# Kernel optimization log

Measured on AMD Instinct MI355X. Metric: run time of the kernel, lower is better.

The kernel has to match this reference:

```python
"""Hybrid decoder trunk: RWKV-7 time-mixing layers followed by MLA layers that share one latent K/V (YOCO-style),
each layer wrapped in a Conformer macaron pair of half-step SwiGLU FFNs, pre-RMSNorm, final RMSNorm.

Inputs:  x (BATCH, SEQ, D_MODEL) float32, positions (BATCH, SEQ) int32, plus all learned parameters.
Output:  (BATCH, SEQ, D_MODEL).
"""
import jax, jax.numpy as jnp
from jax import lax

D_MODEL = 1024
BATCH = 8
SEQ = 4096
DEPTH = 2

N_A_LAYERS = DEPTH // 2
N_B_LAYERS = DEPTH - N_A_LAYERS

RWKV_HEAD_SIZE = 64
RWKV_HEADS = D_MODEL // RWKV_HEAD_SIZE
DECAY_LORA = 64
AAA_LORA = 64
GATE_LORA = 128
GN_EPS = 64e-5

MLA_HEADS = 8
QK_NOPE_DIM = 128
QK_ROPE_DIM = 64
V_HEAD_DIM = 128
Q_LORA_RANK = 512
KV_LORA_RANK = 256
ROPE_THETA = 10000.0
Q_BLOCK = 128
MAX_POS_OFFSET = 2048

D_FF = 2816
RMS_EPS = 1e-6


def rmsnorm(x, g):
    xf = x.astype(jnp.float32)
    y = xf * lax.rsqrt(jnp.mean(xf * xf, axis=-1, keepdims=True) + RMS_EPS)
    return (y * g.astype(jnp.float32)).astype(x.dtype)


def swiglu(x, w_gate, w_up, w_down):
    return (jax.nn.silu(x @ w_gate) * (x @ w_up)) @ w_down


def rope_tables(positions):
    inv_freq = ROPE_THETA ** (-jnp.arange(0, QK_ROPE_DIM, 2, dtype=jnp.float32) / QK_ROPE_DIM)
    ang = positions.astype(jnp.float32)[..., None] * inv_freq
    return jnp.cos(ang), jnp.sin(ang)


def apply_rope(x, cos, sin):
    half = x.shape[-1] // 2
    xf = x.astype(jnp.float32)
    x1, x2 = xf[..., :half], xf[..., half:]
    return jnp.concatenate([x1 * cos - x2 * sin, x2 * cos + x1 * sin], axis=-1).astype(x.dtype)


def wkv7_scan(r, decay, k, v, kk, a):
    B, S, H, N = r.shape

    def step(state, inp):
        r_t, w_t, k_t, v_t, kk_t, a_t = inp
        sa = jnp.einsum("bhvk,bhk->bhv", state, kk_t)
        state = (state * w_t[:, :, None, :]
                 - sa[..., None] * (kk_t * a_t)[:, :, None, :]
                 + v_t[..., None] * k_t[:, :, None, :])
        y_t = jnp.einsum("bhvk,bhk->bhv", state, r_t)
        return state, y_t

    xs = tuple(jnp.moveaxis(t, 1, 0) for t in (r, decay, k, v, kk, a))
    state0 = jnp.zeros((B, H, N, N), jnp.float32)
    _, ys = lax.scan(step, state0, xs)
    return jnp.moveaxis(ys, 0, 1)


def rwkv7_time_mix(x, mix, w_r, w_k, w_v, w_o, w0, w1, w2, a0, a1, a2, g1, g2, k_k, k_a, r_k, gn_w, gn_b):
    B, S, D = x.shape
    H, N = RWKV_HEADS, RWKV_HEAD_SIZE
    f32 = jnp.float32
    xx = jnp.pad(x, ((0, 0), (1, 0), (0, 0)))[:, :-1] - x
    xr, xw, xk, xv, xa, xg = (x + xx * mix[i] for i in range(6))
    r = xr @ w_r
    k = xk @ w_k
    v = xv @ w_v
    w_log = -jax.nn.softplus(-(w0 + jnp.tanh(xw @ w1) @ w2).astype(f32)) - 0.5
    decay = jnp.exp(-jnp.exp(w_log))
    a = jax.nn.sigmoid((a0 + (xa @ a1) @ a2).astype(f32))
    g = jax.nn.sigmoid(xg @ g1) @ g2
    kk = (k * k_k).astype(f32).reshape(B, S, H, N)
    kk = kk * lax.rsqrt(jnp.maximum(jnp.sum(kk * kk, axis=-1, keepdims=True), 1e-24))
    k = k.astype(f32) * (1.0 + (a - 1.0) * k_a.astype(f32))
    heads = lambda t: t.astype(f32).reshape(B, S, H, N)
    rh, kh, vh = heads(r), heads(k), heads(v)
    y = wkv7_scan(rh, heads(decay), kh, vh, kk, heads(a))
    mu = jnp.mean(y, axis=-1, keepdims=True)
    var = jnp.mean(jnp.square(y - mu), axis=-1, keepdims=True)
    yn = ((y - mu) * lax.rsqrt(var + GN_EPS)).reshape(B, S, D) * gn_w.astype(f32) + gn_b.astype(f32)
    bonus = jnp.sum(rh * kh * r_k.astype(f32), axis=-1, keepdims=True) * vh
    out = (yn + bonus.reshape(B, S, D)).astype(x.dtype) * g
    return out @ w_o


def mla_shared_kv(h, kv_norm_g, w_dkv, kv_latent_g, w_ukv, cos, sin):
    B, S, _ = h.shape
    ckv = rmsnorm(h, kv_norm_g) @ w_dkv
    c, k_rope = ckv[..., :KV_LORA_RANK], ckv[..., KV_LORA_RANK:]
    c = rmsnorm(c, kv_latent_g)
    kv = (c @ w_ukv).reshape(B, S, MLA_HEADS, QK_NOPE_DIM + V_HEAD_DIM)
    k_nope, v = kv[..., :QK_NOPE_DIM], kv[..., QK_NOPE_DIM:]
    k_rope = apply_rope(k_rope, cos, sin)
    return k_nope, k_rope, v


def mla_attention(x, w_dq, q_latent_g, w_uq, w_o, k_nope, k_rope, v, cos, sin):
    B, S, _ = x.shape
    q = (rmsnorm(x @ w_dq, q_latent_g) @ w_uq).reshape(B, S, MLA_HEADS, QK_NOPE_DIM + QK_ROPE_DIM)
    q_nope = q[..., :QK_NOPE_DIM]
    q_rope = apply_rope(q[..., QK_NOPE_DIM:], cos[:, :, None, :], sin[:, :, None, :])
    scale = (QK_NOPE_DIM + QK_ROPE_DIM) ** -0.5
    outs = []
    for start in range(0, S, Q_BLOCK):
        end = start + Q_BLOCK
        s = (jnp.einsum("bqhd,bkhd->bhqk", q_nope[:, start:end], k_nope[:, :end])
             + jnp.einsum("bqhd,bkd->bhqk", q_rope[:, start:end], k_rope[:, :end]))
        s = s.astype(jnp.float32) * scale
        mask = (start + jnp.arange(Q_BLOCK))[:, None] >= jnp.arange(end)[None, :]
        p = jax.nn.softmax(jnp.where(mask, s, -1e30), axis=-1).astype(v.dtype)
        outs.append(jnp.einsum("bhqk,bkhd->bqhd", p, v[:, :end]))
    o = jnp.concatenate(outs, axis=1).reshape(B, S, MLA_HEADS * V_HEAD_DIM)
    return o @ w_o


def setup_inputs(seed: int = 0) -> dict:
    key = jax.random.key(seed)
    k = jax.random.split(key, 40)
    f32 = jnp.float32
    D, H, N = D_MODEL, RWKV_HEADS, RWKV_HEAD_SIZE
    na, nb = N_A_LAYERS, N_B_LAYERS
    nrm = lambda i, shape, scale: jax.random.normal(k[i], shape, f32) * scale
    x = nrm(0, (BATCH, SEQ, D), 1.0)
    positions = (jnp.arange(SEQ, dtype=jnp.int32)[None, :]
                 + jax.random.randint(k[1], (BATCH, 1), 0, MAX_POS_OFFSET, dtype=jnp.int32))
    return {
        "x": x,
        "positions": positions,
        "norm_g": 1.0 + nrm(2, (DEPTH, 3, D), 0.02),
        "ffn_w_gate": nrm(3, (DEPTH, 2, D, D_FF), D ** -0.5),
        "ffn_w_up": nrm(4, (DEPTH, 2, D, D_FF), D ** -0.5),
        "ffn_w_down": nrm(5, (DEPTH, 2, D_FF, D), D_FF ** -0.5),
        "rwkv_mix": jax.random.uniform(k[6], (na, 6, D), f32),
        "rwkv_w_r": nrm(7, (na, D, D), D ** -0.5),
        "rwkv_w_k": nrm(8, (na, D, D), D ** -0.5),
        "rwkv_w_v": nrm(9, (na, D, D), D ** -0.5),
        "rwkv_w_o": nrm(10, (na, D, D), D ** -0.5),
        "rwkv_w0": jax.random.uniform(k[11], (na, D), f32, -3.0, 0.5),
        "rwkv_w1": nrm(12, (na, D, DECAY_LORA), D ** -0.5),
        "rwkv_w2": nrm(13, (na, DECAY_LORA, D), 0.1 * DECAY_LORA ** -0.5),
        "rwkv_a0": nrm(14, (na, D), 0.1),
        "rwkv_a1": nrm(15, (na, D, AAA_LORA), D ** -0.5),
        "rwkv_a2": nrm(16, (na, AAA_LORA, D), 0.1 * AAA_LORA ** -0.5),
        "rwkv_g1": nrm(17, (na, D, GATE_LORA), D ** -0.5),
        "rwkv_g2": nrm(18, (na, GATE_LORA, D), GATE_LORA ** -0.5),
        "rwkv_k_k": 0.85 + nrm(19, (na, D), 0.05),
        "rwkv_k_a": 1.0 + nrm(20, (na, D), 0.05),
        "rwkv_r_k": nrm(21, (na, H, N), 0.1),
        "rwkv_gn_w": 1.0 + nrm(22, (na, D), 0.02),
        "rwkv_gn_b": nrm(23, (na, D), 0.02),
        "kv_norm_g": 1.0 + nrm(24, (D,), 0.02),
        "mla_w_dkv": nrm(25, (D, KV_LORA_RANK + QK_ROPE_DIM), D ** -0.5),
        "mla_kv_latent_g": 1.0 + nrm(26, (KV_LORA_RANK,), 0.02),
        "mla_w_ukv": nrm(27, (KV_LORA_RANK, MLA_HEADS * (QK_NOPE_DIM + V_HEAD_DIM)), KV_LORA_RANK ** -0.5),
        "mla_w_dq": nrm(28, (nb, D, Q_LORA_RANK), D ** -0.5),
        "mla_q_latent_g": 1.0 + nrm(29, (nb, Q_LORA_RANK), 0.02),
        "mla_w_uq": nrm(30, (nb, Q_LORA_RANK, MLA_HEADS * (QK_NOPE_DIM + QK_ROPE_DIM)), Q_LORA_RANK ** -0.5),
        "mla_w_o": nrm(31, (nb, MLA_HEADS * V_HEAD_DIM, D), (MLA_HEADS * V_HEAD_DIM) ** -0.5),
        "final_norm_g": 1.0 + nrm(32, (D,), 0.02),
    }


def reference(x, positions, norm_g, ffn_w_gate, ffn_w_up, ffn_w_down,
              rwkv_mix, rwkv_w_r, rwkv_w_k, rwkv_w_v, rwkv_w_o, rwkv_w0, rwkv_w1, rwkv_w2,
              rwkv_a0, rwkv_a1, rwkv_a2, rwkv_g1, rwkv_g2, rwkv_k_k, rwkv_k_a, rwkv_r_k,
              rwkv_gn_w, rwkv_gn_b, kv_norm_g, mla_w_dkv, mla_kv_latent_g, mla_w_ukv,
              mla_w_dq, mla_q_latent_g, mla_w_uq, mla_w_o, final_norm_g):
    cos, sin = rope_tables(positions)
    h = x
    shared_kv = None
    for layer in range(DEPTH):
        if layer == N_A_LAYERS:
            shared_kv = mla_shared_kv(h, kv_norm_g, mla_w_dkv, mla_kv_latent_g, mla_w_ukv, cos, sin)
        h = h + 0.5 * swiglu(rmsnorm(h, norm_g[layer, 0]),
                             ffn_w_gate[layer, 0], ffn_w_up[layer, 0], ffn_w_down[layer, 0])
        hn = rmsnorm(h, norm_g[layer, 1])
        if layer < N_A_LAYERS:
            i = layer
            h = h + rwkv7_time_mix(hn, rwkv_mix[i], rwkv_w_r[i], rwkv_w_k[i], rwkv_w_v[i], rwkv_w_o[i],
                                   rwkv_w0[i], rwkv_w1[i], rwkv_w2[i], rwkv_a0[i], rwkv_a1[i], rwkv_a2[i],
                                   rwkv_g1[i], rwkv_g2[i], rwkv_k_k[i], rwkv_k_a[i], rwkv_r_k[i],
                                   rwkv_gn_w[i], rwkv_gn_b[i])
        else:
            j = layer - N_A_LAYERS
            k_nope, k_rope, v = shared_kv
            h = h + mla_attention(hn, mla_w_dq[j], mla_q_latent_g[j], mla_w_uq[j], mla_w_o[j],
                                  k_nope, k_rope, v, cos, sin)
        h = h + 0.5 * swiglu(rmsnorm(h, norm_g[layer, 2]),
                             ffn_w_gate[layer, 1], ffn_w_up[layer, 1], ffn_w_down[layer, 1])
    return rmsnorm(h, final_norm_g)
```

## Files before the change

### kernel.hip

```cpp
#include <hip/hip_runtime.h>
#include <hip/hip_cooperative_groups.h>
#include <cstdio>
#include <cstdint>
namespace cg = cooperative_groups;

#define LAS __attribute__((address_space(3)))
typedef unsigned short bf16_t;
typedef short bf16x8 __attribute__((ext_vector_type(8)));
typedef float f32x4 __attribute__((ext_vector_type(4)));
typedef float f32x16 __attribute__((ext_vector_type(16)));
typedef unsigned u32x4 __attribute__((ext_vector_type(4)));
typedef unsigned u32x2 __attribute__((ext_vector_type(2)));
typedef float f32x2 __attribute__((ext_vector_type(2)));

constexpr int T = 32768, D = 1024, FF = 2816, SEQ = 4096, NB = 8;
constexpr float RMS_EPS = 1e-6f, GN_EPS = 64e-5f;
constexpr float LOG2E = 1.4426950408889634f;
constexpr float QSCALE = 0.07216878364870322f * 1.4426950408889634f;

constexpr size_t MiB = 1u << 20;
constexpr size_t WS_SLOTH = MiB / 2;
constexpr size_t WS_SLOTC = WS_SLOTH + 2 * MiB;
constexpr size_t WS_SLOTQ = WS_SLOTC + MiB / 2;
constexpr size_t WS_W = 4 * MiB;
// ... 515 lines not shown
#pragma unroll
        for (int j = 0; j < 4; ++j) gv[j] = *((const f32x4*)g + lane + 64 * j);
        if ((t0 & (SEQ - 1)) == 0) {
#pragma unroll
            for (int j = 0; j < 4; ++j) prev[j] = (f32x4){0.f, 0.f, 0.f, 0.f};
        } else {
            float ss = 0.f;
#pragma unroll
            for (int j = 0; j < 4; ++j) { prev[j] = *((const f32x4*)(h + (size_t)(t0 - 1) * D) + lane + 64 * j); ss += (prev[j][0] * prev[j][0] + prev[j][1] * prev[j][1]) + (prev[j][2] * prev[j][2] + prev[j][3] * prev[j][3]); }
            const float rs = __builtin_amdgcn_rsqf(wave_sum(ss) * (1.0f / 1024.0f) + RMS_EPS);
#pragma unroll
            for (int j = 0; j < 4; ++j) prev[j] = prev[j] * rs * gv[j];
        }
        for (int t = t0; t < t0 + 16; ++t) {
            f32x4 cur[4]; float ss = 0.f;
#pragma unroll
            for (int j = 0; j < 4; ++j) { cur[j] = *((const f32x4*)(h + (size_t)t * D) + lane + 64 * j); ss += (cur[j][0] * cur[j][0] + cur[j][1] * cur[j][1]) + (cur[j][2] * cur[j][2] + cur[j][3] * cur[j][3]); }
            const float rs = __builtin_amdgcn_rsqf(wave_sum(ss) * (1.0f / 1024.0f) + RMS_EPS);
#pragma unroll
            for (int j = 0; j < 4; ++j) {
                const f32x4 hn = cur[j] * rs * gv[j]; const f32x4 xx = prev[j] - hn; prev[j] = hn;
                const f32x4 mr = *((const f32x4*)(mix + 0 * D) + lane + 64 * j), mk = *((const f32x4*)(mix + 2 * D) + lane + 64 * j), mv = *((const f32x4*)(mix + 3 * D) + lane + 64 * j);
                const f32x4 xr = hn + xx * mr, xk = hn + xx * mk, xv = hn + xx * mv;
                u32x2 w;
                w.x = cvt_pk_bf16(xr[0], xr[1]); w.y = cvt_pk_bf16(xr[2], xr[3]); *((u32x2*)(X1 + (size_t)t * 2048) + lane + 64 * j) = w;
                w.x = cvt_pk_bf16(xx[0], xx[1]); w.y = cvt_pk_bf16(xx[2], xx[3]); *((u32x2*)(X1 + (size_t)t * 2048 + 1024) + lane + 64 * j) = w;
                w.x = cvt_pk_bf16(xk[0], xk[1]); w.y = cvt_pk_bf16(xk[2], xk[3]); *((u32x2*)(XK + (size_t)t * D) + lane + 64 * j) = w;
                w.x = cvt_pk_bf16(xv[0], xv[1]); w.y = cvt_pk_bf16(xv[2], xv[3]); *((u32x2*)(XV + (size_t)t * D) + lane + 64 * j) = w;
            }
        }
    }
}

constexpr int TC = 32;
__device__ __forceinline__ void p_scan(const Ctx& F, const Args& a) {
    const bf16_t* Rb = (const bf16_t*)(a.ws + A_R); const bf16_t* Kb = (const bf16_t*)(a.ws + A_KK); const bf16_t* Vb = (const bf16_t*)(a.ws + A_VV);
    const bf16_t* Eb = (const bf16_t*)(a.ws + A_E); const bf16_t* Ab = (const bf16_t*)(a.ws + A_AA); bf16_t* Gb = (bf16_t*)(a.ws + A_G);
    const float* k_k = a.in[19]; const float* k_a = a.in[20]; const float* r_k = a.in[21]; const float* gn_w = a.in[22]; const float* gn_b = a.in[23];
    LAS float* sR = (LAS float*)(F.lds); LAS float* sW = sR + TC * 64; LAS float* sK = sW + TC * 64; LAS float* sV = sK + TC * 64;
    LAS float* sKK = sV + TC * 64; LAS float* sKA = sKK + TC * 64; LAS float* sY = sKA + TC * 64; LAS float* sBo = sY + TC * 64;
    const int tid = fresh_tid(F.wave), lane = tid & 63, wave = __builtin_amdgcn_readfirstlane(tid >> 6);
    const int irow = wave * 8 + (lane >> 3), kseg = (lane & 7) * 8;
    const int ptt = tid >> 4, pc = (tid & 15) * 4;
    for (int unit0 = F.vcu; unit0 < 2 * NB * 16; unit0 += F.G) {
        const int unit = unit0 & 127; const bool shadow = unit0 >= 128;
        const int b = unit >> 4, hd = unit & 15; const int cbase = hd * 64;
        float S[8];
#pragma unroll
        for (int j = 0; j < 8; ++j) S[j] = 0.f;
        const f32x4 kkv = *(const f32x4*)(k_k + cbase + pc), kav = *(const f32x4*)(k_a + cbase + pc), rkv = *(const f32x4*)(r_k + cbase + pc);
        const f32x4 gw = *(const f32x4*)(gn_w + cbase + pc), gb = *(const f32x4*)(gn_b + cbase + pc);
        for (int c0 = 0; c0 < SEQ; c0 += TC) {
            const size_t gidx = (size_t)(b * SEQ + c0 + ptt) * D + cbase + pc;
            {
                const f32x4 r = unpack4(*(const u32x2*)(Rb + gidx)), k = unpack4(*(const u32x2*)(Kb + gidx)), v = unpack4(*(const u32x2*)(Vb + gidx));
                const f32x4 e = unpack4(*(const u32x2*)(Eb + gidx)), aa = unpack4(*(const u32x2*)(Ab + gidx));
                f32x4 kk = k * kkv; float ss = (kk[0] * kk[0] + kk[1] * kk[1]) + (kk[2] * kk[2] + kk[3] * kk[3]); ss = red16(ss);
                kk = kk * __builtin_amdgcn_rsqf(fmaxf(ss, 1e-24f));
                const f32x4 kp = k * (1.0f + (aa - 1.0f) * kav);
                const f32x4 rk = r * kp * rkv; const float bo = red16((rk[0] + rk[1]) + (rk[2] + rk[3]));
                f32x4 w;
#pragma unroll
                for (int i = 0; i < 4; ++i) w[i] = __builtin_amdgcn_exp2f(-e[i] * LOG2E);
                const int o = ptt * 64 + pc;
                *(LAS f32x4*)(sR + o) = r; *(LAS f32x4*)(sW + o) = w; *(LAS f32x4*)(sK + o) = kp; *(LAS f32x4*)(sV + o) = v; *(LAS f32x4*)(sKK + o) = kk; *(LAS f32x4*)(sKA + o) = kk * aa;
                if ((tid & 15) == 0) sBo[ptt] = bo;
            }
            __syncthreads();
#pragma unroll 2
            for (int t = 0; t < TC; ++t) {
                const int o = t * 64 + kseg;
                const f32x4 kk0 = *(const LAS f32x4*)(sKK + o), kk1 = *(const LAS f32x4*)(sKK + o + 4);
                const f32x4 w0 = *(const LAS f32x4*)(sW + o), w1 = *(const LAS f32x4*)(sW + o + 4);
                const f32x4 ka0 = *(const LAS f32x4*)(sKA + o), ka1 = *(const LAS f32x4*)(sKA + o + 4);
                const f32x4 kp0 = *(const LAS f32x4*)(sK + o), kp1 = *(const LAS f32x4*)(sK + o + 4);
                const f32x4 r0 = *(const LAS f32x4*)(sR + o), r1 = *(const LAS f32x4*)(sR + o + 4);
                const float vv = sV[t * 64 + irow];
                float sa = ((S[0] * kk0[0] + S[1] * kk0[1]) + (S[2] * kk0[2] + S[3] * kk0[3])) + ((S[4] * kk1[0] + S[5] * kk1[1]) + (S[6] * kk1[2] + S[7] * kk1[3]));
                sa = red8(sa);
#pragma unroll
                for (int j = 0; j < 4; ++j) { S[j] = S[j] * w0[j] + (vv * kp0[j] - sa * ka0[j]); S[4 + j] = S[4 + j] * w1[j] + (vv * kp1[j] - sa * ka1[j]); }
                float y = ((S[0] * r0[0] + S[1] * r0[1]) + (S[2] * r0[2] + S[3] * r0[3])) + ((S[4] * r1[0] + S[5] * r1[1]) + (S[6] * r1[2] + S[7] * r1[3]));
                y = red8(y);
                if ((lane & 7) == 0) sY[t * 64 + irow] = y;
            }
            __syncthreads();
            {
                const int o = ptt * 64 + pc;
                const f32x4 y = *(const LAS f32x4*)(sY + o), v = *(const LAS f32x4*)(sV + o);
                const float mu = red16((y[0] + y[1]) + (y[2] + y[3])) * (1.0f / 64.0f);
                const f32x4 d = y - mu; const float var = red16((d[0] * d[0] + d[1] * d[1]) + (d[2] * d[2] + d[3] * d[3])) * (1.0f / 64.0f);
                const float rs = __builtin_amdgcn_rsqf(var + GN_EPS); const float bo = sBo[ptt];
                const f32x4 gg = unpack4(*(const u32x2*)(Gb + gidx));
                const f32x4 ov = (d * rs * gw + gb + v * bo) * gg;
                u32x2 w; w.x = cvt_pk_bf16(ov[0], ov[1]); w.y = cvt_pk_bf16(ov[2], ov[3]); if (!shadow) *(u32x2*)(Gb + gidx) = w;
            }
            __syncthreads();
        }
    }
}


__device__ __forceinline__ void p_scan2(const Ctx& F, const Args& a) {
    const bf16_t* Rb = (const bf16_t*)(a.ws + A_R); const bf16_t* Kb = (const bf16_t*)(a.ws + A_KK); const bf16_t* Vb = (const bf16_t*)(a.ws + A_VV);
    const bf16_t* Eb = (const bf16_t*)(a.ws + A_E); const bf16_t* Ab = (const bf16_t*)(a.ws + A_AA); bf16_t* Yb = (bf16_t*)(a.ws + A_G); float* Bon = (float*)(a.ws + A_BON);
    const float* k_k = a.in[19]; const float* k_a = a.in[20]; const float* r_k = a.in[21];
    LAS float* sR = (LAS float*)(F.lds); LAS float* sW = sR + TC * 64; LAS float* sK = sW + TC * 64; LAS float* sV = sK + TC * 64;
    LAS float* sKK = sV + TC * 64; LAS float* sKA = sKK + TC * 64; LAS float* sY = sKA + TC * 64;
    const int tid = fresh_tid(F.wave), lane = tid & 63, wave = __builtin_amdgcn_readfirstlane(tid >> 6);
    const int lrow = wave * 8 + (lane >> 3), kseg = (lane & 7) * 8;
    const int ptt = tid >> 4, pc = (tid & 15) * 4;
    for (int unit = F.vcu; unit < 2 * NB * 16; unit += F.G) {
        const int bh = unit >> 1, half = unit & 1, b = bh >> 4, hd = bh & 15, cbase = hd * 64;
        f32x4 S0 = (f32x4){0.f, 0.f, 0.f, 0.f}, S1 = (f32x4){0.f, 0.f, 0.f, 0.f};
        const f32x4 kkv = *(const f32x4*)(k_k + cbase + pc), kav = *(const f32x4*)(k_a + cbase + pc), rkv = *(const f32x4*)(r_k + cbase + pc);
        size_t gidx = (size_t)(b * SEQ + ptt) * D + cbase + pc;
        u32x2 qr = *(const u32x2*)(Rb + gidx), qk = *(const u32x2*)(Kb + gidx), qv = *(const u32x2*)(Vb + gidx), qe = *(const u32x2*)(Eb + gidx), qa = *(const u32x2*)(Ab + gidx);
        for (int c0 = 0; c0 < SEQ; c0 += TC) {
            {
                const f32x4 r = unpack4(qr), k = unpack4(qk), v = unpack4(qv), e = unpack4(qe), aa = unpack4(qa);
                f32x4 kk = k * kkv; float ss = (kk[0] * kk[0] + kk[1] * kk[1]) + (kk[2] * kk[2] + kk[3] * kk[3]); ss = red16(ss);
                kk = kk * __builtin_amdgcn_rsqf(fmaxf(ss, 1e-24f));
                const f32x4 kp = k * (1.0f + (aa - 1.0f) * kav);
                const f32x4 rk = r * kp * rkv; const float bo = red16((rk[0] + rk[1]) + (rk[2] + rk[3]));
                f32x4 w;
#pragma unroll
                for (int i = 0; i < 4; ++i) w[i] = __builtin_amdgcn_exp2f(-e[i] * LOG2E);
                const int o = ptt * 64 + pc;
                *(LAS f32x4*)(sR + o) = r; *(LAS f32x4*)(sW + o) = w; *(LAS f32x4*)(sK + o) = kp; *(LAS f32x4*)(sV + o) = v; *(LAS f32x4*)(sKK + o) = kk; *(LAS f32x4*)(sKA + o) = kk * aa;
                if (half == 0 && (tid & 15) == 0) Bon[(size_t)(b * SEQ + c0 + ptt) * 16 + hd] = bo;
            }
            __syncthreads();
            if (c0 + TC < SEQ) { gidx += (size_t)TC * D;
                qr = *(const u32x2*)(Rb + gidx); qk = *(const u32x2*)(Kb + gidx); qv = *(const u32x2*)(Vb + gidx); qe = *(const u32x2*)(Eb + gidx); qa = *(const u32x2*)(Ab + gidx); }
            if (wave < 4) {
#define SCAN_LD(P, tt) { const int o_ = (tt) * 64 + kseg; \
                kk0##P = *(const LAS f32x4*)(sKK + o_); kk1##P = *(const LAS f32x4*)(sKK + o_ + 4); w0##P = *(const LAS f32x4*)(sW + o_); w1##P = *(const LAS f32x4*)(sW + o_ + 4); \
                ka0##P = *(const LAS f32x4*)(sKA + o_); ka1##P = *(const LAS f32x4*)(sKA + o_ + 4); kp0##P = *(const LAS f32x4*)(sK + o_); kp1##P = *(const LAS f32x4*)(sK + o_ + 4); \
                r0##P = *(const LAS f32x4*)(sR + o_); r1##P = *(const LAS f32x4*)(sR + o_ + 4); vv##P = sV[(tt) * 64 + half * 32 + lrow]; }
#define SCAN_STEP(P, tt) { f32x4 p4 = S0 * kk0##P; p4 = S1 * kk1##P + p4; const float sa = red8((p4[0] + p4[1]) + (p4[2] + p4[3])); \
                S0 = S0 * w0##P + (kp0##P * vv##P - ka0##P * sa); S1 = S1 * w1##P + (kp1##P * vv##P - ka1##P * sa); \
                f32x4 y4 = S0 * r0##P; y4 = S1 * r1##P + y4; sY[(tt) * 256 + tid] = (y4[0] + y4[1]) + (y4[2] + y4[3]); }
                f32x4 kk0A, kk1A, w0A, w1A, ka0A, ka1A, kp0A, kp1A, r0A, r1A; float vvA;
                f32x4 kk0B, kk1B, w0B, w1B, ka0B, ka1B, kp0B, kp1B, r0B, r1B; float vvB;
                SCAN_LD(A, 0)
#pragma unroll 2
                for (int t = 0; t < TC; t += 2) {
                    SCAN_LD(B, t + 1)
                    SCAN_STEP(A, t)
                    SCAN_LD(A, (t + 2 < TC) ? t + 2 : t)
                    SCAN_STEP(B, t + 1)
                }
#undef SCAN_LD
#undef SCAN_STEP
            }
            __syncthreads();
            {
                const int tok = tid >> 4, r2 = (tid & 15) * 2;
                const LAS f32x4* q = (const LAS f32x4*)(sY + tok * 256 + r2 * 8);
                const f32x4 s0 = q[0] + q[1], s1 = q[2] + q[3];
                *(unsigned*)(Yb + (size_t)(b * SEQ + c0 + tok) * D + cbase + half * 32 + r2) = cvt_pk_bf16((s0[0] + s0[1]) + (s0[2] + s0[3]), (s1[0] + s1[1]) + (s1[2] + s1[3]));
            }
        }
        __syncthreads();
    }
}
__device__ __forceinline__ void p_post(const Ctx& F, const Args& a) {
    bf16_t* Yb = (bf16_t*)(a.ws + A_G); const bf16_t* Vb = (const bf16_t*)(a.ws + A_VV); const bf16_t* Gg = (const bf16_t*)(a.ws + A_E); const float* Bon = (const float*)(a.ws + A_BON);
    const float* gn_w = a.in[22]; const float* gn_b = a.in[23];
    const int tid = fresh_tid(F.wave), grp = tid >> 4, gl = tid & 15;
    for (int item = F.vcu * 32 + grp; item < T * 16; item += F.G * 32) {
        const int tok = item >> 4, hd = item & 15; const size_t idx = (size_t)tok * D + hd * 64 + 4 * gl;
        const f32x4 y = unpack4(*(const u32x2*)(Yb + idx)), v = unpack4(*(const u32x2*)(Vb + idx)), g = unpack4(*(const u32x2*)(Gg + idx));
        const float bo = Bon[(size_t)tok * 16 + hd];
        const f32x4 gw = *(const f32x4*)(gn_w + hd * 64 + 4 * gl), gb = *(const f32x4*)(gn_b + hd * 64 + 4 * gl);
        const float mu = red16((y[0] + y[1]) + (y[2] + y[3])) * (1.0f / 64.0f);
        const f32x4 d = y - mu; const float var = red16((d[0] * d[0] + d[1] * d[1]) + (d[2] * d[2] + d[3] * d[3])) * (1.0f / 64.0f);
        const float rs = __builtin_amdgcn_rsqf(var + GN_EPS);
        const f32x4 ov = (d * rs * gw + gb + v * bo) * g;
        u32x2 w; w.x = cvt_pk_bf16(ov[0], ov[1]); w.y = cvt_pk_bf16(ov[2], ov[3]); *(u32x2*)(Yb + idx) = w;
    }
}

constexpr int KROW = 400, VROW = 144, KBUF = 64 * KROW, VBUF = 128 * VROW, ABUF = KBUF + VBUF;
__device__ __forceinline__ void attn_unit(LAS unsigned char* lds, const bf16_t* qn, const bf16_t* qr, const bf16_t* kn, const bf16_t* kr, const bf16_t* vt, bf16_t* o_out, int b, int h, int qb, int wave_s) {
    const int tid = fresh_tid(wave_s), lane = tid & 63, wid = __builtin_amdgcn_readfirstlane(tid >> 6), r32 = lane & 31, hi = lane >> 5;
    const int tok0 = b * SEQ, q0 = qb * 256 + wid * 32;
    bf16x8 qf[12];
    { const size_t tq = (size_t)(tok0 + q0 + r32);
#pragma unroll
      for (int d = 0; d < 8; ++d) qf[d] = *(const bf16x8*)(qn + tq * D + h * 128 + d * 16 + hi * 8);
#pragma unroll
      for (int d = 0; d < 4; ++d) qf[8 + d] = *(const bf16x8*)(qr + tq * 512 + h * 64 + d * 16 + hi * 8); }
    const int NT = (qb + 1) * 4;
    const int kkey0 = tid >> 4, kch0 = tid & 15;
    const int rkey = tid >> 3, rch = tid & 7;
    const int vrow0 = tid >> 3, vch = tid & 7;
    const bf16_t* gk0 = kn + (size_t)(tok0 + kkey0) * D + h * 128 + kch0 * 8;
    const bf16_t* gk1 = gk0 + (size_t)32 * D;
    const bf16_t* gr = kr + (size_t)(tok0 + rkey) * 64 + rch * 8;
    const bf16_t* gv0 = vt + (size_t)(h * 128 + vrow0) * T + tok0 + vch * 8;
    const bf16_t* gv1 = gv0 + (size_t)64 * T;
    const int lk0 = kkey0 * KROW + kch0 * 16, lk1 = lk0 + 32 * KROW, lr = rkey * KROW + 256 + rch * 16, lv0 = KBUF + vrow0 * VROW + vch * 16, lv1 = lv0 + 64 * VROW;
    const int pr = (r32 & 0x13) | ((r32 & 4) << 1) | ((r32 & 8) >> 1);
    const int kfo = pr * KROW + hi * 16, vfo = KBUF + r32 * VROW + hi * 16;
    u32x4 ld0, ld1, ld2, ld3, ld4;
    ld0 = *(const u32x4*)gk0; ld1 = *(const u32x4*)gk1; ld2 = *(const u32x4*)gr; ld3 = *(const u32x4*)gv0; ld4 = *(const u32x4*)gv1;
    __syncthreads();
    *(LAS u32x4*)(lds + lk0) = ld0; *(LAS u32x4*)(lds + lk1) = ld1; *(LAS u32x4*)(lds + lr) = ld2; *(LAS u32x4*)(lds + lv0) = ld3; *(LAS u32x4*)(lds + lv1) = ld4;
    __syncthreads();
    float mrun = -1e30f, lrun = 0.f;
    f32x16 o[4];
#pragma unroll
    for (int d = 0; d < 4; ++d) o[d] = f32x16{};
    for (int t = 0; t < NT; ++t) {
        const int cb = (t & 1) * ABUF, nb = ((t + 1) & 1) * ABUF;
        const bool more = (t + 1 < NT);
        if (more) { const size_t ko = (size_t)(t + 1) * 64 * D, ro = (size_t)(t + 1) * 64 * 64, vo = (size_t)(t + 1) * 64;
            ld0 = *(const u32x4*)(gk0 + ko); ld1 = *(const u32x4*)(gk1 + ko); ld2 = *(const u32x4*)(gr + ro); ld3 = *(const u32x4*)(gv0 + vo); ld4 = *(const u32x4*)(gv1 + vo); }
        if (64 * t <= q0 + 31) {
            f32x16 s0 = f32x16{}, s1 = f32x16{};
            __builtin_amdgcn_s_setprio(1);
#pragma unroll
            for (int d = 0; d < 12; ++d) {
                const bf16x8 k0 = *(const LAS bf16x8*)(lds + cb + kfo + d * 32), k1 = *(const LAS bf16x8*)(lds + cb + kfo + 32 * KROW + d * 32);
                s0 = __builtin_amdgcn_mfma_f32_32x32x16_bf16(k0, qf[d], s0, 0, 0, 0);
                s1 = __builtin_amdgcn_mfma_f32_32x32x16_bf16(k1, qf[d], s1, 0, 0, 0);
            }
            __builtin_amdgcn_s_setprio(0);
            if (64 * t + 63 > q0) {
                const int qi = q0 + r32, kb0 = 64 * t + 8 * hi;
#pragma unroll
                for (int r = 0; r < 16; ++r) { const int key = kb0 + 16 * (r >> 3) + (r & 7); if (key > qi) s0[r] = -1e30f; if (key + 32 > qi) s1[r] = -1e30f; }
            }
            float mx = fmaxf(fmaxf(s0[0], s1[0]), s0[1]);
#pragma unroll
            for (int r = 1; r < 16; ++r) mx = fmaxf(fmaxf(mx, s1[r]), (r < 15) ? s0[r + 1] : s1[r]);
            { auto rr = __builtin_amdgcn_permlane32_swap(__float_as_uint(mx), __float_as_uint(mx), false, false); mx = fmaxf(__uint_as_float(rr[0]), __uint_as_float(rr[1])); }
            if (__any(mx - mrun > 8.0f)) {
                const float mnew = fmaxf(mrun, mx); const float alpha = __builtin_amdgcn_exp2f(mrun - mnew); mrun = mnew; lrun *= alpha;
#pragma unroll
                for (int d = 0; d < 4; ++d) o[d] = o[d] * alpha;
            }
            float ps = 0.f;
#pragma unroll
            for (int r = 0; r < 16; ++r) { s0[r] = __builtin_amdgcn_exp2f(s0[r] - mrun); s1[r] = __builtin_amdgcn_exp2f(s1[r] - mrun); ps += s0[r] + s1[r]; }
            lrun += ps;
            bf16x8 pf[4];
            { u32x4 w;
              w.x = cvt_pk_bf16(s0[0], s0[1]); w.y = cvt_pk_bf16(s0[2], s0[3]); w.z = cvt_pk_bf16(s0[4], s0[5]); w.w = cvt_pk_bf16(s0[6], s0[7]); pf[0] = __builtin_bit_cast(bf16x8, w);
              w.x = cvt_pk_bf16(s0[8], s0[9]); w.y = cvt_pk_bf16(s0[10], s0[11]); w.z = cvt_pk_bf16(s0[12], s0[13]); w.w = cvt_pk_bf16(s0[14], s0[15]); pf[1] = __builtin_bit_cast(bf16x8, w);
              w.x = cvt_pk_bf16(s1[0], s1[1]); w.y = cvt_pk_bf16(s1[2], s1[3]); w.z = cvt_pk_bf16(s1[4], s1[5]); w.w = cvt_pk_bf16(s1[6], s1[7]); pf[2] = __builtin_bit_cast(bf16x8, w);
              w.x = cvt_pk_bf16(s1[8], s1[9]); w.y = cvt_pk_bf16(s1[10], s1[11]); w.z = cvt_pk_bf16(s1[12], s1[13]); w.w = cvt_pk_bf16(s1[14], s1[15]); pf[3] = __builtin_bit_cast(bf16x8, w); }
            __builtin_amdgcn_s_setprio(1);
#pragma unroll
            for (int d = 0; d < 4; ++d)
#pragma unroll
                for (int ks = 0; ks < 4; ++ks) {
                    const bf16x8 vf = *(const LAS bf16x8*)(lds + cb + vfo + d * 32 * VROW + ks * 32);
                    o[d] = __builtin_amdgcn_mfma_f32_32x32x16_bf16(vf, pf[ks], o[d], 0, 0, 0);
                }
            __builtin_amdgcn_s_setprio(0);
        }
        if (more) { *(LAS u32x4*)(lds + nb + lk0) = ld0; *(LAS u32x4*)(lds + nb + lk1) = ld1; *(LAS u32x4*)(lds + nb + lr) = ld2; *(LAS u32x4*)(lds + nb + lv0) = ld3; *(LAS u32x4*)(lds + nb + lv1) = ld4; }
        __syncthreads();
    }
    { auto rr = __builtin_amdgcn_permlane32_swap(__float_as_uint(lrun), __float_as_uint(lrun), false, false); lrun = __uint_as_float(rr[0]) + __uint_as_float(rr[1]); }
    const float rl = __builtin_amdgcn_rcpf(lrun);
    bf16_t* op = o_out + (size_t)(tok0 + q0 + r32) * D + h * 128 + 4 * hi;
#pragma unroll
    for (int d = 0; d < 4; ++d)
#pragma unroll
        for (int r4 = 0; r4 < 4; ++r4) { u32x2 w; w.x = cvt_pk_bf16(o[d][4 * r4] * rl, o[d][4 * r4 + 1] * rl); w.y = cvt_pk_bf16(o[d][4 * r4 + 2] * rl, o[d][4 * r4 + 3] * rl);
            *(u32x2*)(op + 32 * d + 8 * r4) = w; }
}
__device__ __forceinline__ void p_attn(const Ctx& F, const Args& a) {
    const bf16_t* qn = (const bf16_t*)(a.ws + A_QN); const bf16_t* qr = (const bf16_t*)(a.ws + A_QR);
    const bf16_t* kn = (const bf16_t*)(a.ws + A_KN); const bf16_t* kr = (const bf16_t*)(a.ws + A_KR); const bf16_t* vt = (const bf16_t*)(a.ws + A_VT);
    bf16_t* oo = (bf16_t*)(a.ws + A_QN);
    for (int p = F.vcu; p < 512; p += F.G) {
        const int bh = p >> 3, s = p & 7;
        attn_unit(F.lds, qn, qr, kn, kr, vt, oo, bh >> 3, bh & 7, 15 - s, F.wave);
        attn_unit(F.lds, qn, qr, kn, kr, vt, oo, bh >> 3, bh & 7, s, F.wave);
    }
}

__device__ __forceinline__ void p_final(const Ctx& F, const Args& a) {
    float* h = a.out; const float* g = a.in[32];
    const int tid = fresh_tid(F.wave), lane = tid & 63, wave = __builtin_amdgcn_readfirstlane(tid >> 6);
    const int gw = F.vcu * 8 + wave, NGW = F.G * 8;
    f32x4 gv[4];
#pragma unroll
    for (int j = 0; j < 4; ++j) gv[j] = *((const f32x4*)g + lane + 64 * j);
    for (int m = gw; m < T; m += NGW) {
        f32x4 v[4]; float ss = 0.f;
#pragma unroll
        for (int j = 0; j < 4; ++j) { v[j] = *((const f32x4*)(h + (size_t)m * D) + lane + 64 * j); ss += (v[j][0] * v[j][0] + v[j][1] * v[j][1]) + (v[j][2] * v[j][2] + v[j][3] * v[j][3]); }
        const float rs = __builtin_amdgcn_rsqf(wave_sum(ss) * (1.0f / 1024.0f) + RMS_EPS);
#pragma unroll
        for (int j = 0; j < 4; ++j) *((f32x4*)(h + (size_t)m * D) + lane + 64 * j) = v[j] * rs * gv[j];
    }
}

__device__ __forceinline__ void my_grid_sync(unsigned* cnt, unsigned G, int wave_s) {
    asm volatile("s_waitcnt vmcnt(0) lgkmcnt(0)" ::: "memory");
    __syncthreads();
    if (fresh_tid(wave_s) == 0) {
        __builtin_amdgcn_fence(__ATOMIC_RELEASE, "agent");
        asm volatile("s_waitcnt vmcnt(0)" ::: "memory");
        __hip_atomic_fetch_add(cnt, 1u, __ATOMIC_RELAXED, __HIP_MEMORY_SCOPE_AGENT);
        while (__hip_atomic_load(cnt, __ATOMIC_RELAXED, __HIP_MEMORY_SCOPE_AGENT) < G) __builtin_amdgcn_s_sleep(4);
        __builtin_amdgcn_fence(__ATOMIC_ACQUIRE, "agent");
        asm volatile("s_waitcnt vmcnt(0)" ::: "memory");
    }
    __syncthreads();
}
#define GSYNC() do { my_grid_sync(bar_words + 64 * bar_idx, (unsigned)F.G, F.wave); ++bar_idx; } while (0)
#define RUN_GEMM(EPI_T, epi, Aptr, lda_, Bptr, ldb_, M_, N_, K_) do { pg8::Gemm g_{(const bf16_t*)(Aptr), (lda_), (const bf16_t*)(Bptr), (ldb_), (M_), (N_), (K_)}; \
    pg8::StaticOrder S_; S_.init((M_), (N_), F.G, (int)blockIdx.x); pg8::gemm_phase<EPI_T>(F.lds, g_, S_, (epi), F.wave); } while (0)

__global__ void __launch_bounds__(512, 2) fwd_mega(Args a) {
    extern __shared__ __attribute__((aligned(16))) unsigned char lds_raw[];
    cg::grid_group grid = cg::this_grid();
    Ctx F; F.lds = (LAS unsigned char*)lds_raw; F.wave = __builtin_amdgcn_readfirstlane((int)threadIdx.x >> 6);
    F.G = gridDim.x; { const int bx = blockIdx.x; F.vcu = (F.G % 8 == 0) ? (bx % 8) * (F.G / 8) + bx / 8 : bx; }
    unsigned char* ws = a.ws;
    float* slotsH = (float*)(ws + WS_SLOTH); float* slotsC = (float*)(ws + WS_SLOTC); float* slotsQ = (float*)(ws + WS_SLOTQ);
    bf16_t* HB = (bf16_t*)(ws + A_HB); bf16_t* MID = (bf16_t*)(ws + A_MID);
    const float* cosT = (const float*)(ws + A_COS); const float* sinT = (const float*)(ws + A_SIN);
    bf16_t* WUG = (bf16_t*)(ws + W_UG); bf16_t* WDN = (bf16_t*)(ws + W_DN);

    unsigned* bar_words = (unsigned*)ws;
    if (a.ph_hi - a.ph_lo > 1) grid.sync();
    if (a.ph_lo <= 0 && 0 < a.ph_hi) {
    p0_prologue(F, a);
    }
    if (a.ph_lo <= 0 && 1 < a.ph_hi) my_grid_sync(bar_words + 64 * 0, (unsigned)F.G, F.wave);
    if (a.ph_lo <= 1 && 1 < a.ph_hi) {
    { EpiSwiglu E{MID, slotsH, nullptr, nullptr, nullptr, nullptr, nullptr}; RUN_GEMM(EpiSwiglu, E, HB, D, WUG, D, T, 5632, D); }
    }
    if (a.ph_lo <= 1 && 2 < a.ph_hi) my_grid_sync(bar_words + 64 * 1, (unsigned)F.G, F.wave);
    if (a.ph_lo <= 2 && 2 < a.ph_hi) {
    { EpiResid E{a.in[0], a.out, nullptr, nullptr, 0.5f}; RUN_GEMM(EpiResid, E, MID, FF, WDN, FF, T, D, FF); }
    }
    if (a.ph_lo <= 2 && 3 < a.ph_hi) my_grid_sync(bar_words + 64 * 2, (unsigned)F.G, F.wave);
    if (a.ph_lo <= 3 && 3 < a.ph_hi) {
    p_premix(F, a);
    }
    if (a.ph_lo <= 3 && 4 < a.ph_hi) my_grid_sync(bar_words + 64 * 3, (unsigned)F.G, F.wave);
    if (a.ph_lo <= 4 && 4 < a.ph_hi) {
    { EpiRL E{(bf16_t*)(ws + A_R), (bf16_t*)(ws + A_LM)}; RUN_GEMM(EpiRL, E, ws + A_X1, 2048, ws + W_RL, 2048, T, 1280, 2048); }
    }
    if (a.ph_lo <= 4 && 5 < a.ph_hi) my_grid_sync(bar_words + 64 * 4, (unsigned)F.G, F.wave);
    if (a.ph_lo <= 5 && 5 < a.ph_hi) {
    { EpiBf16 E{(bf16_t*)(ws + A_KK), D}; RUN_GEMM(EpiBf16, E, ws + A_XK, D, ws + W_K, D, T, D, D); }
    { EpiBf16 E{(bf16_t*)(ws + A_VV), D}; RUN_GEMM(EpiBf16, E, ws + A_XV, D, ws + W_V, D, T, D, D); }
    }
    if (a.ph_lo <= 5 && 6 < a.ph_hi) my_grid_sync(bar_words + 64 * 5, (unsigned)F.G, F.wave);
    if (a.ph_lo <= 6 && 6 < a.ph_hi) {
    { EpiLoraUp E{ws, a.in[11], a.in[14], 0, A_G}; RUN_GEMM(EpiLoraUp, E, ws + A_LM, 256, ws + W_LU, 256, T, 2048, 256); }
    }
    if (a.ph_lo <= 6 && 7 < a.ph_hi) my_grid_sync(bar_words + 64 * 6, (unsigned)F.G, F.wave);
    if (a.ph_lo <= 7 && 7 < a.ph_hi) {
    p_scan2(F, a);
    }
    if (a.ph_lo <= 7 && 8 < a.ph_hi) my_grid_sync(bar_words + 64 * 7, (unsigned)F.G, F.wave);
    if (a.ph_lo <= 8 && 8 < a.ph_hi) {
    { EpiLoraUp E{ws, a.in[11], a.in[14], 2, A_E}; RUN_GEMM(EpiLoraUp, E, ws + A_LM, 256, ws + W_LU + (size_t)2048 * 256 * 2, 256, T, 1024, 256); }
    }
    if (a.ph_lo <= 8 && 9 < a.ph_hi) my_grid_sync(bar_words + 64 * 8, (unsigned)F.G, F.wave);
    if (a.ph_lo <= 9 && 9 < a.ph_hi) {
    p_post(F, a);
    }
    if (a.ph_lo <= 9 && 10 < a.ph_hi) my_grid_sync(bar_words + 64 * 9, (unsigned)F.G, F.wave);
    if (a.ph_lo <= 10 && 10 < a.ph_hi) {
    { EpiResid E{a.out, a.out, HB, slotsH, 1.0f}; RUN_GEMM(EpiResid, E, ws + A_G, D, ws + W_O, D, T, D, D); }
    }
    if (a.ph_lo <= 10 && 11 < a.ph_hi) my_grid_sync(bar_words + 64 * 10, (unsigned)F.G, F.wave);
    if (a.ph_lo <= 11 && 11 < a.ph_hi) {
    { EpiSwiglu E{MID, slotsH, nullptr, nullptr, nullptr, nullptr, nullptr}; RUN_GEMM(EpiSwiglu, E, HB, D, WUG + (size_t)1 * 6144 * D, D, T, 5632, D); }
    }
    if (a.ph_lo <= 11 && 12 < a.ph_hi) my_grid_sync(bar_words + 64 * 11, (unsigned)F.G, F.wave);
    if (a.ph_lo <= 12 && 12 < a.ph_hi) {
    { EpiResid E{a.out, a.out, HB, slotsH, 0.5f}; RUN_GEMM(EpiResid, E, MID, FF, WDN + (size_t)1 * D * FF, FF, T, D, FF); }
    }
    if (a.ph_lo <= 12 && 13 < a.ph_hi) my_grid_sync(bar_words + 64 * 12, (unsigned)F.G, F.wave);
    if (a.ph_lo <= 13 && 13 < a.ph_hi) {
    { EpiSwiglu E{MID, slotsH, (bf16_t*)(ws + A_C), slotsC, (bf16_t*)(ws + A_KR), cosT, sinT}; RUN_GEMM(EpiSwiglu, E, HB, D, WUG + (size_t)2 * 6144 * D, D, T, 6144, D); }
    }
    if (a.ph_lo <= 13 && 14 < a.ph_hi) my_grid_sync(bar_words + 64 * 13, (unsigned)F.G, F.wave);
    if (a.ph_lo <= 14 && 14 < a.ph_hi) {
    { EpiResid E{a.out, a.out, HB, slotsH, 0.5f}; RUN_GEMM(EpiResid, E, MID, FF, WDN + (size_t)2 * D * FF, FF, T, D, FF); }
    { EpiKnope E{(bf16_t*)(ws + A_KN), slotsC}; RUN_GEMM(EpiKnope, E, ws + A_C, 256, ws + W_KN, 256, T, D, 256); }
    { EpiVt E{(bf16_t*)(ws + A_VT), slotsC}; RUN_GEMM(EpiVt, E, ws + W_VT, 256, ws + A_C, 256, D, T, 256); }
    }
    if (a.ph_lo <= 14 && 15 < a.ph_hi) my_grid_sync(bar_words + 64 * 14, (unsigned)F.G, F.wave);
    if (a.ph_lo <= 15 && 15 < a.ph_hi) {
    { EpiQlat E{(bf16_t*)(ws + A_QLAT), slotsH, slotsQ}; RUN_GEMM(EpiQlat, E, HB, D, ws + W_DQ, D, T, 512, D); }
    }
    if (a.ph_lo <= 15 && 16 < a.ph_hi) my_grid_sync(bar_words + 64 * 15, (unsigned)F.G, F.wave);
    if (a.ph_lo <= 16 && 16 < a.ph_hi) {
    { EpiQ E{(bf16_t*)(ws + A_QN), (bf16_t*)(ws + A_QR), slotsQ, cosT, sinT}; RUN_GEMM(EpiQ, E, ws + A_QLAT, 512, ws + W_UQ, 512, T, 1536, 512); }
    }
    if (a.ph_lo <= 16 && 17 < a.ph_hi) my_grid_sync(bar_words + 64 * 16, (unsigned)F.G, F.wave);
    if (a.ph_lo <= 17 && 17 < a.ph_hi) {
    p_attn(F, a);
    }
    if (a.ph_lo <= 17 && 18 < a.ph_hi) my_grid_sync(bar_words + 64 * 17, (unsigned)F.G, F.wave);
    if (a.ph_lo <= 18 && 18 < a.ph_hi) {
    { EpiResid E{a.out, a.out, HB, slotsH, 1.0f}; RUN_GEMM(EpiResid, E, ws + A_QN, D, ws + W_MO, D, T, D, D); }
    }
    if (a.ph_lo <= 18 && 19 < a.ph_hi) my_grid_sync(bar_words + 64 * 18, (unsigned)F.G, F.wave);
    if (a.ph_lo <= 19 && 19 < a.ph_hi) {
    { EpiSwiglu E{MID, slotsH, nullptr, nullptr, nullptr, nullptr, nullptr}; RUN_GEMM(EpiSwiglu, E, HB, D, WUG + (size_t)3 * 6144 * D, D, T, 5632, D); }
    }
    if (a.ph_lo <= 19 && 20 < a.ph_hi) my_grid_sync(bar_words + 64 * 19, (unsigned)F.G, F.wave);
    if (a.ph_lo <= 20 && 20 < a.ph_hi) {
    { EpiResid E{a.out, a.out, nullptr, nullptr, 0.5f}; RUN_GEMM(EpiResid, E, MID, FF, WDN + (size_t)3 * D * FF, FF, T, D, FF); }
    }
    if (a.ph_lo <= 20 && 21 < a.ph_hi) my_grid_sync(bar_words + 64 * 20, (unsigned)F.G, F.wave);
    if (a.ph_lo <= 21 && 21 < a.ph_hi) {
    p_final(F, a);
    }
}

extern "C" void kernel_launch(void* const* d_in, const int* in_sizes, int n_in, void* d_out, int out_size, void* d_ws, size_t ws_size, hipStream_t stream) {
    static int grid = 0;
    if (grid == 0) {
        if (n_in != 33 || out_size != T * D || ws_size < WS_NEED) { fprintf(stderr, "kernel_launch: unexpected shapes: n_in %d out %d ws %zu (need %zu)\n", n_in, out_size, ws_size, (size_t)WS_NEED); grid = -1; return; }
        int dev = 0, cus = 0, per_cu = 0;
        (void)hipGetDevice(&dev); (void)hipDeviceGetAttribute(&cus, hipDeviceAttributeMultiprocessorCount, dev);
        (void)hipFuncSetAttribute((const void*)fwd_mega, hipFuncAttributeMaxDynamicSharedMemorySize, LDS_BYTES);
        (void)hipOccupancyMaxActiveBlocksPerMultiprocessor(&per_cu, (const void*)fwd_mega, 512, LDS_BYTES);
        (void)hipGetLastError();
        grid = cus > 0 ? cus : 256;
        if (grid > 256) grid = 256;
    }
    if (grid < 0) return;
    (void)hipMemsetAsync(d_ws, 0, 65536, stream);
    Args a{};
    for (int i = 0; i < 33; ++i) a.in[i] = (const float*)d_in[i];
    a.pos = (const int*)d_in[1]; a.out = (float*)d_out; a.ws = (unsigned char*)d_ws;
    hipError_t e = hipSuccess;
#if N_LAUNCHES == 1
    a.ph_lo = 0; a.ph_hi = NPHASES;
    { void* args[] = {&a}; e = hipLaunchCooperativeKernel((void*)fwd_mega, dim3(grid), dim3(512), args, LDS_BYTES, stream); }
#else
    for (int p = 0; p < NPHASES; ++p) { a.ph_lo = p; a.ph_hi = p + 1; hipLaunchKernelGGL(fwd_mega, dim3(grid), dim3(512), LDS_BYTES, stream, a); }
    e = hipPeekAtLastError();
#endif
    if (e != hipSuccess) fprintf(stderr, "cooperative launch failed: %s (grid %d)\n", hipGetErrorString(e), grid);
}
```

Baseline: 4.718 ms.

## Replace flat grid barrier with hierarchical per-XCD two-level barrier

The grid-wide barrier between phases now uses per-XCD counters. Blocks first count how many peers share their XCC (read from a hardware register), then the last arriver on each XCD alone signals a top-level counter and releases its local peers through a per-XCD generation word. The aim is to cut cross-die atomic contention, since 256 blocks no longer spin on one agent-scope counter at each of about 20 syncs. It also removes the initial cooperative grid.sync, which adds risk: the barrier now relies on every block registering its XCC count before any block's first sync completes discovery.

```diff
diff --git a/kernel.hip b/kernel.hip
--- a/kernel.hip
+++ b/kernel.hip
@@ -841,16 +841,43 @@
     }
 }
 
-__device__ __forceinline__ void my_grid_sync(unsigned* cnt, unsigned G, int wave_s) {
+#define XB_XCNT(j)  (256  + 64 * (j))
+#define XB_XSUB(j)  (1280 + 64 * (j))
+#define XB_XGEN(j)  (2304 + 64 * (j))
+#define XB_TOP      3328
+#define XB_TOPGEN   3392
+__device__ __forceinline__ unsigned xb_ld(unsigned* p)              { return __hip_atomic_load(p, __ATOMIC_RELAXED, __HIP_MEMORY_SCOPE_AGENT); }
+__device__ __forceinline__ unsigned xb_add(unsigned* p, unsigned v) { return __hip_atomic_fetch_add(p, v, __ATOMIC_RELAXED, __HIP_MEMORY_SCOPE_AGENT); }
+__device__ __forceinline__ void my_grid_sync(unsigned* bar, unsigned G, int wave_s, unsigned x, volatile LAS unsigned* st) {
     asm volatile("s_waitcnt vmcnt(0) lgkmcnt(0)" ::: "memory");
     __syncthreads();
     if (fresh_tid(wave_s) == 0) {
-        __builtin_amdgcn_fence(__ATOMIC_RELEASE, "agent");
-        asm volatile("s_waitcnt vmcnt(0)" ::: "memory");
-        __hip_atomic_fetch_add(cnt, 1u, __ATOMIC_RELAXED, __HIP_MEMORY_SCOPE_AGENT);
-        while (__hip_atomic_load(cnt, __ATOMIC_RELAXED, __HIP_MEMORY_SCOPE_AGENT) < G) __builtin_amdgcn_s_sleep(4);
-        __builtin_amdgcn_fence(__ATOMIC_ACQUIRE, "agent");
-        asm volatile("s_waitcnt vmcnt(0)" ::: "memory");
+        unsigned nloc = st[0], nx = st[1];
+        if (nloc == 0u) {
+            for (;;) { unsigned sum = 0u, cnt = 0u, mine = 0u;
+#pragma unroll
+                for (unsigned j = 0; j < 16; ++j) { const unsigned c = xb_ld(&bar[XB_XCNT(j)]); sum += c; cnt += (c > 0u) ? 1u : 0u; mine = (j == x) ? c : mine; }
+                if (sum == G) { nloc = mine; nx = cnt; break; }
+                __builtin_amdgcn_s_sleep(1); }
+            st[0] = nloc; st[1] = nx;
+        }
+        const unsigned old = xb_add(&bar[XB_XSUB(x)], 1u);
+        const unsigned gen = old / nloc;
+        if (old + 1u == (gen + 1u) * nloc) {
+            __builtin_amdgcn_fence(__ATOMIC_RELEASE, "agent");
+            asm volatile("s_waitcnt vmcnt(0)" ::: "memory");
+            const unsigned og = xb_add(&bar[XB_TOP], 1u);
+            const unsigned tg = og / nx;
+            if (og + 1u == (tg + 1u) * nx) xb_add(&bar[XB_TOPGEN], 1u);
+            else while (xb_ld(&bar[XB_TOPGEN]) == tg) __builtin_amdgcn_s_sleep(1);
+            __builtin_amdgcn_fence(__ATOMIC_ACQUIRE, "agent");
+            xb_add(&bar[XB_XGEN(x)], 1u);
+            asm volatile("s_waitcnt vmcnt(0)" ::: "memory");
+        } else {
+            while (xb_ld(&bar[XB_XGEN(x)]) == gen) __builtin_amdgcn_s_sleep(1);
+            __builtin_amdgcn_fence(__ATOMIC_ACQUIRE, "agent");
+            asm volatile("s_waitcnt vmcnt(0)" ::: "memory");
+        }
     }
     __syncthreads();
 }
@@ -870,94 +897,98 @@
     bf16_t* WUG = (bf16_t*)(ws + W_UG); bf16_t* WDN = (bf16_t*)(ws + W_DN);
 
     unsigned* bar_words = (unsigned*)ws;
-    if (a.ph_hi - a.ph_lo > 1) grid.sync();
+    if (a.ph_hi > 1000) grid.sync();
+    const unsigned xcc = (unsigned)__builtin_amdgcn_s_getreg((3 << 11) | 20) & 0xFu;
+    volatile LAS unsigned* xst = (volatile LAS unsigned*)(F.lds + 131072 + 64);
+    if (fresh_tid(F.wave) == 0) { xst[0] = 0u; xst[1] = 0u; (void)xb_add(&bar_words[XB_XCNT(xcc)], 1u); }
+    __syncthreads();
     if (a.ph_lo <= 0 && 0 < a.ph_hi) {
     p0_prologue(F, a);
     }
-    if (a.ph_lo <= 0 && 1 < a.ph_hi) my_grid_sync(bar_words + 64 * 0, (unsigned)F.G, F.wave);
+    if (a.ph_lo <= 0 && 1 < a.ph_hi) my_grid_sync(bar_words, (unsigned)F.G, F.wave, xcc, xst);
     if (a.ph_lo <= 1 && 1 < a.ph_hi) {
     { EpiSwiglu E{MID, slotsH, nullptr, nullptr, nullptr, nullptr, nullptr}; RUN_GEMM(EpiSwiglu, E, HB, D, WUG, D, T, 5632, D); }
     }
-    if (a.ph_lo <= 1 && 2 < a.ph_hi) my_grid_sync(bar_words + 64 * 1, (unsigned)F.G, F.wave);
+    if (a.ph_lo <= 1 && 2 < a.ph_hi) my_grid_sync(bar_words, (unsigned)F.G, F.wave, xcc, xst);
     if (a.ph_lo <= 2 && 2 < a.ph_hi) {
     { EpiResid E{a.in[0], a.out, nullptr, nullptr, 0.5f}; RUN_GEMM(EpiResid, E, MID, FF, WDN, FF, T, D, FF); }
     }
-    if (a.ph_lo <= 2 && 3 < a.ph_hi) my_grid_sync(bar_words + 64 * 2, (unsigned)F.G, F.wave);
+    if (a.ph_lo <= 2 && 3 < a.ph_hi) my_grid_sync(bar_words, (unsigned)F.G, F.wave, xcc, xst);
     if (a.ph_lo <= 3 && 3 < a.ph_hi) {
     p_premix(F, a);
     }
-    if (a.ph_lo <= 3 && 4 < a.ph_hi) my_grid_sync(bar_words + 64 * 3, (unsigned)F.G, F.wave);
+    if (a.ph_lo <= 3 && 4 < a.ph_hi) my_grid_sync(bar_words, (unsigned)F.G, F.wave, xcc, xst);
     if (a.ph_lo <= 4 && 4 < a.ph_hi) {
     { EpiRL E{(bf16_t*)(ws + A_R), (bf16_t*)(ws + A_LM)}; RUN_GEMM(EpiRL, E, ws + A_X1, 2048, ws + W_RL, 2048, T, 1280, 2048); }
     }
-    if (a.ph_lo <= 4 && 5 < a.ph_hi) my_grid_sync(bar_words + 64 * 4, (unsigned)F.G, F.wave);
+    if (a.ph_lo <= 4 && 5 < a.ph_hi) my_grid_sync(bar_words, (unsigned)F.G, F.wave, xcc, xst);
     if (a.ph_lo <= 5 && 5 < a.ph_hi) {
     { EpiBf16 E{(bf16_t*)(ws + A_KK), D}; RUN_GEMM(EpiBf16, E, ws + A_XK, D, ws + W_K, D, T, D, D); }
     { EpiBf16 E{(bf16_t*)(ws + A_VV), D}; RUN_GEMM(EpiBf16, E, ws + A_XV, D, ws + W_V, D, T, D, D); }
     }
-    if (a.ph_lo <= 5 && 6 < a.ph_hi) my_grid_sync(bar_words + 64 * 5, (unsigned)F.G, F.wave);
+    if (a.ph_lo <= 5 && 6 < a.ph_hi) my_grid_sync(bar_words, (unsigned)F.G, F.wave, xcc, xst);
     if (a.ph_lo <= 6 && 6 < a.ph_hi) {
     { EpiLoraUp E{ws, a.in[11], a.in[14], 0, A_G}; RUN_GEMM(EpiLoraUp, E, ws + A_LM, 256, ws + W_LU, 256, T, 2048, 256); }
     }
-    if (a.ph_lo <= 6 && 7 < a.ph_hi) my_grid_sync(bar_words + 64 * 6, (unsigned)F.G, F.wave);
+    if (a.ph_lo <= 6 && 7 < a.ph_hi) my_grid_sync(bar_words, (unsigned)F.G, F.wave, xcc, xst);
     if (a.ph_lo <= 7 && 7 < a.ph_hi) {
     p_scan2(F, a);
     }
-    if (a.ph_lo <= 7 && 8 < a.ph_hi) my_grid_sync(bar_words + 64 * 7, (unsigned)F.G, F.wave);
+    if (a.ph_lo <= 7 && 8 < a.ph_hi) my_grid_sync(bar_words, (unsigned)F.G, F.wave, xcc, xst);
     if (a.ph_lo <= 8 && 8 < a.ph_hi) {
     { EpiLoraUp E{ws, a.in[11], a.in[14], 2, A_E}; RUN_GEMM(EpiLoraUp, E, ws + A_LM, 256, ws + W_LU + (size_t)2048 * 256 * 2, 256, T, 1024, 256); }
     }
-    if (a.ph_lo <= 8 && 9 < a.ph_hi) my_grid_sync(bar_words + 64 * 8, (unsigned)F.G, F.wave);
+    if (a.ph_lo <= 8 && 9 < a.ph_hi) my_grid_sync(bar_words, (unsigned)F.G, F.wave, xcc, xst);
     if (a.ph_lo <= 9 && 9 < a.ph_hi) {
     p_post(F, a);
     }
-    if (a.ph_lo <= 9 && 10 < a.ph_hi) my_grid_sync(bar_words + 64 * 9, (unsigned)F.G, F.wave);
+    if (a.ph_lo <= 9 && 10 < a.ph_hi) my_grid_sync(bar_words, (unsigned)F.G, F.wave, xcc, xst);
     if (a.ph_lo <= 10 && 10 < a.ph_hi) {
     { EpiResid E{a.out, a.out, HB, slotsH, 1.0f}; RUN_GEMM(EpiResid, E, ws + A_G, D, ws + W_O, D, T, D, D); }
     }
-    if (a.ph_lo <= 10 && 11 < a.ph_hi) my_grid_sync(bar_words + 64 * 10, (unsigned)F.G, F.wave);
+    if (a.ph_lo <= 10 && 11 < a.ph_hi) my_grid_sync(bar_words, (unsigned)F.G, F.wave, xcc, xst);
     if (a.ph_lo <= 11 && 11 < a.ph_hi) {
     { EpiSwiglu E{MID, slotsH, nullptr, nullptr, nullptr, nullptr, nullptr}; RUN_GEMM(EpiSwiglu, E, HB, D, WUG + (size_t)1 * 6144 * D, D, T, 5632, D); }
     }
-    if (a.ph_lo <= 11 && 12 < a.ph_hi) my_grid_sync(bar_words + 64 * 11, (unsigned)F.G, F.wave);
+    if (a.ph_lo <= 11 && 12 < a.ph_hi) my_grid_sync(bar_words, (unsigned)F.G, F.wave, xcc, xst);
     if (a.ph_lo <= 12 && 12 < a.ph_hi) {
     { EpiResid E{a.out, a.out, HB, slotsH, 0.5f}; RUN_GEMM(EpiResid, E, MID, FF, WDN + (size_t)1 * D * FF, FF, T, D, FF); }
     }
-    if (a.ph_lo <= 12 && 13 < a.ph_hi) my_grid_sync(bar_words + 64 * 12, (unsigned)F.G, F.wave);
+    if (a.ph_lo <= 12 && 13 < a.ph_hi) my_grid_sync(bar_words, (unsigned)F.G, F.wave, xcc, xst);
     if (a.ph_lo <= 13 && 13 < a.ph_hi) {
     { EpiSwiglu E{MID, slotsH, (bf16_t*)(ws + A_C), slotsC, (bf16_t*)(ws + A_KR), cosT, sinT}; RUN_GEMM(EpiSwiglu, E, HB, D, WUG + (size_t)2 * 6144 * D, D, T, 6144, D); }
     }
-    if (a.ph_lo <= 13 && 14 < a.ph_hi) my_grid_sync(bar_words + 64 * 13, (unsigned)F.G, F.wave);
+    if (a.ph_lo <= 13 && 14 < a.ph_hi) my_grid_sync(bar_words, (unsigned)F.G, F.wave, xcc, xst);
     if (a.ph_lo <= 14 && 14 < a.ph_hi) {
     { EpiResid E{a.out, a.out, HB, slotsH, 0.5f}; RUN_GEMM(EpiResid, E, MID, FF, WDN + (size_t)2 * D * FF, FF, T, D, FF); }
     { EpiKnope E{(bf16_t*)(ws + A_KN), slotsC}; RUN_GEMM(EpiKnope, E, ws + A_C, 256, ws + W_KN, 256, T, D, 256); }
     { EpiVt E{(bf16_t*)(ws + A_VT), slotsC}; RUN_GEMM(EpiVt, E, ws + W_VT, 256, ws + A_C, 256, D, T, 256); }
     }
-    if (a.ph_lo <= 14 && 15 < a.ph_hi) my_grid_sync(bar_words + 64 * 14, (unsigned)F.G, F.wave);
+    if (a.ph_lo <= 14 && 15 < a.ph_hi) my_grid_sync(bar_words, (unsigned)F.G, F.wave, xcc, xst);
     if (a.ph_lo <= 15 && 15 < a.ph_hi) {
     { EpiQlat E{(bf16_t*)(ws + A_QLAT), slotsH, slotsQ}; RUN_GEMM(EpiQlat, E, HB, D, ws + W_DQ, D, T, 512, D); }
     }
-    if (a.ph_lo <= 15 && 16 < a.ph_hi) my_grid_sync(bar_words + 64 * 15, (unsigned)F.G, F.wave);
+    if (a.ph_lo <= 15 && 16 < a.ph_hi) my_grid_sync(bar_words, (unsigned)F.G, F.wave, xcc, xst);
     if (a.ph_lo <= 16 && 16 < a.ph_hi) {
     { EpiQ E{(bf16_t*)(ws + A_QN), (bf16_t*)(ws + A_QR), slotsQ, cosT, sinT}; RUN_GEMM(EpiQ, E, ws + A_QLAT, 512, ws + W_UQ, 512, T, 1536, 512); }
     }
-    if (a.ph_lo <= 16 && 17 < a.ph_hi) my_grid_sync(bar_words + 64 * 16, (unsigned)F.G, F.wave);
+    if (a.ph_lo <= 16 && 17 < a.ph_hi) my_grid_sync(bar_words, (unsigned)F.G, F.wave, xcc, xst);
     if (a.ph_lo <= 17 && 17 < a.ph_hi) {
     p_attn(F, a);
     }
-    if (a.ph_lo <= 17 && 18 < a.ph_hi) my_grid_sync(bar_words + 64 * 17, (unsigned)F.G, F.wave);
+    if (a.ph_lo <= 17 && 18 < a.ph_hi) my_grid_sync(bar_words, (unsigned)F.G, F.wave, xcc, xst);
     if (a.ph_lo <= 18 && 18 < a.ph_hi) {
     { EpiResid E{a.out, a.out, HB, slotsH, 1.0f}; RUN_GEMM(EpiResid, E, ws + A_QN, D, ws + W_MO, D, T, D, D); }
     }
-    if (a.ph_lo <= 18 && 19 < a.ph_hi) my_grid_sync(bar_words + 64 * 18, (unsigned)F.G, F.wave);
+    if (a.ph_lo <= 18 && 19 < a.ph_hi) my_grid_sync(bar_words, (unsigned)F.G, F.wave, xcc, xst);
     if (a.ph_lo <= 19 && 19 < a.ph_hi) {
     { EpiSwiglu E{MID, slotsH, nullptr, nullptr, nullptr, nullptr, nullptr}; RUN_GEMM(EpiSwiglu, E, HB, D, WUG + (size_t)3 * 6144 * D, D, T, 5632, D); }
     }
-    if (a.ph_lo <= 19 && 20 < a.ph_hi) my_grid_sync(bar_words + 64 * 19, (unsigned)F.G, F.wave);
+    if (a.ph_lo <= 19 && 20 < a.ph_hi) my_grid_sync(bar_words, (unsigned)F.G, F.wave, xcc, xst);
     if (a.ph_lo <= 20 && 20 < a.ph_hi) {
     { EpiResid E{a.out, a.out, nullptr, nullptr, 0.5f}; RUN_GEMM(EpiResid, E, MID, FF, WDN + (size_t)3 * D * FF, FF, T, D, FF); }
     }
-    if (a.ph_lo <= 20 && 21 < a.ph_hi) my_grid_sync(bar_words + 64 * 20, (unsigned)F.G, F.wave);
+    if (a.ph_lo <= 20 && 21 < a.ph_hi) my_grid_sync(bar_words, (unsigned)F.G, F.wave, xcc, xst);
     if (a.ph_lo <= 21 && 21 < a.ph_hi) {
     p_final(F, a);
     }
```

After: 4.455 ms. 5.6% less time.
